# Optimization experiments

Measured on AMD Instinct MI355X. Metric: run time of the kernel, lower is better.

## Reference

```python
"""Hybrid causal decoder trunk: DEPTH layers, each a single pre-RMSNorm mixer sub-layer with three parallel token mixers.

Each layer:
  h = RMSNorm(x)
  p = h @ W_in   (one combined projection; columns partitioned among all mixers plus the merge gates)
  A: short gated convolution   yA = Wout_A( silu(gA) * B * conv3(C * xA) )
  B: DSA-style sparse attention (lightning indexer -> top-k key gather -> softmax attention with QK-norm + rotary), times silu gate, Wout_B
  C: multi-scale causal pooling (windows 2/4/8/16 per channel group, mean minus token), per-group linear, per-channel scale, silu gate, Wout_C
  x = x + W_o( sigmoid(gate_A)*yA + sigmoid(gate_B)*yB + sigmoid(gate_C)*yC )

Input  x: (BATCH, SEQ, D_MODEL) float32.
Output   : (BATCH, SEQ, D_MODEL) residual stream after DEPTH layers.
"""
import jax, jax.numpy as jnp
from jax import lax

D_MODEL = 1024
BATCH = 4
SEQ = 8192
DEPTH = 4

CONV_WIDTH = 512
CONV_KSIZE = 3
ATTN_HEADS = 8
HEAD_DIM = 64
ATTN_WIDTH = ATTN_HEADS * HEAD_DIM
IDX_HEADS = 8
IDX_DIM = 64
INDEX_TOPK = 256
Q_BLOCK = 128
ROPE_THETA = 10000.0
POOL_WINDOWS = (2, 4, 8, 16)
POOL_GROUPS = 4
POOL_WIDTH = 512
POOL_GROUP_DIM = POOL_WIDTH // POOL_GROUPS
N_BRANCHES = 3
RMS_EPS = 1e-6

IN_SPLITS = (CONV_WIDTH, CONV_WIDTH, CONV_WIDTH, CONV_WIDTH,
             ATTN_WIDTH, ATTN_WIDTH, ATTN_WIDTH, ATTN_WIDTH,
             IDX_HEADS * IDX_DIM, IDX_DIM, IDX_HEADS,
             POOL_WIDTH, POOL_WIDTH,
             N_BRANCHES * D_MODEL)
IN_WIDTH = 4 * CONV_WIDTH + 4 * ATTN_WIDTH + IDX_HEADS * IDX_DIM + IDX_DIM + IDX_HEADS + 2 * POOL_WIDTH + N_BRANCHES * D_MODEL


def rms_norm(x, g):
    xf = x.astype(jnp.float32)
    y = xf * lax.rsqrt(jnp.mean(xf * xf, axis=-1, keepdims=True) + RMS_EPS)
    return (y * g.astype(jnp.float32)).astype(x.dtype)


def split_columns(p):
    out = []
    off = 0
    for n in IN_SPLITS:
        out.append(p[..., off:off + n])
        off += n
    return out


def rope_tables(seq_len, dim):
    inv = 1.0 / (ROPE_THETA ** (jnp.arange(0, dim, 2, dtype=jnp.float32) / dim))
    ang = jnp.arange(seq_len, dtype=jnp.float32)[:, None] * inv[None, :]
    return jnp.cos(ang), jnp.sin(ang)


def apply_rope(x, cos, sin):
    xf = x.astype(jnp.float32)
    half = xf.shape[-1] // 2
    x1, x2 = xf[..., :half], xf[..., half:]
    c, s = cos[None, :, None, :], sin[None, :, None, :]
    return jnp.concatenate([x1 * c - x2 * s, x2 * c + x1 * s], axis=-1).astype(x.dtype)


def short_conv_mixer(b, c, xin, gate, conv_w, w_out):
    S = xin.shape[1]
    z = c * xin
    zp = jnp.pad(z, ((0, 0), (CONV_KSIZE - 1, 0), (0, 0)))
    y = conv_w[0] * zp[:, 0:S]
    for j in range(1, CONV_KSIZE):
        y = y + conv_w[j] * zp[:, j:j + S]
    y = b * y * jax.nn.silu(gate)
    return y @ w_out


def sparse_attention_mixer(q, k, v, gate, iq, ik, iw, q_g, k_g, cos, sin, w_out):
    B, S, _ = q.shape
    q = apply_rope(rms_norm(q.reshape(B, S, ATTN_HEADS, HEAD_DIM), q_g), cos, sin)
    k = apply_rope(rms_norm(k.reshape(B, S, ATTN_HEADS, HEAD_DIM), k_g), cos, sin)
    v = v.reshape(B, S, ATTN_HEADS, HEAD_DIM)
    iq = apply_rope(iq.reshape(B, S, IDX_HEADS, IDX_DIM), cos, sin)
    ik = apply_rope(ik[:, :, None, :], cos, sin)[:, :, 0, :]
    top_k = min(INDEX_TOPK, S // 4)
    nb = S // Q_BLOCK

    def to_blocks(a):
        return jnp.swapaxes(a.reshape((B, nb, Q_BLOCK) + a.shape[2:]), 0, 1)

    starts = jnp.arange(nb, dtype=jnp.int32) * Q_BLOCK
    key_pos = jnp.arange(S, dtype=jnp.int32)

    def block_fn(args):
        qb, iqb, iwb, t0 = args
        tq = t0 + jnp.arange(Q_BLOCK, dtype=jnp.int32)
        sc = jnp.einsum('bqhd,bsd->bqhs', iqb, ik).astype(jnp.float32) * (IDX_DIM ** -0.5)
        score = jnp.einsum('bqhs,bqh->bqs', jax.nn.relu(sc), iwb.astype(jnp.float32)) * (IDX_HEADS ** -0.5)
        admissible = key_pos[None, :] <= tq[:, None]
        score = jnp.where(admissible[None], score, -jnp.inf)
        _, idx = lax.top_k(score, top_k)
        valid = idx <= tq[None, :, None]
        k_sel = jax.vmap(lambda kb, ib: kb[ib])(k, idx)
        v_sel = jax.vmap(lambda vb, ib: vb[ib])(v, idx)
        s = jnp.einsum('bqhd,bqkhd->bhqk', qb, k_sel).astype(jnp.float32) * (HEAD_DIM ** -0.5)
        s = jnp.where(valid[:, None], s, -jnp.inf)
        p = jax.nn.softmax(s, axis=-1).astype(v.dtype)
        return jnp.einsum('bhqk,bqkhd->bqhd', p, v_sel)

    o = lax.map(block_fn, (to_blocks(q), to_blocks(iq), to_blocks(iw), starts))
    o = jnp.swapaxes(o, 0, 1).reshape(B, S, ATTN_WIDTH)
    return (o * jax.nn.silu(gate)) @ w_out


def pool_mixer(u, gate, pool_w, pool_scale, w_out):
    B, S, _ = u.shape
    ug = u.reshape(B, S, POOL_GROUPS, POOL_GROUP_DIM)
    cs = jnp.cumsum(ug.astype(jnp.float32), axis=1)
    t = jnp.arange(S)
    means = []
    for gi, w in enumerate(POOL_WINDOWS):
        c = cs[:, :, gi]
        lagged = jnp.pad(c, ((0, 0), (w, 0), (0, 0)))[:, :S]
        cnt = jnp.minimum(t + 1, w).astype(jnp.float32)[None, :, None]
        means.append((c - lagged) / cnt)
    pooled = (jnp.stack(means, axis=2) - ug.astype(jnp.float32)).astype(u.dtype)
    mixed = jnp.einsum('bsgc,gcd->bsgd', pooled, pool_w).reshape(B, S, POOL_WIDTH)
    y = mixed * pool_scale * jax.nn.silu(gate)
    return y @ w_out


def setup_inputs(seed: int = 0) -> dict:
    key = jax.random.key(seed)
    ks = jax.random.split(key, 13)
    f32 = jnp.float32
    L = DEPTH
    return {
        "x": jax.random.normal(ks[0], (BATCH, SEQ, D_MODEL), f32),
        "norm_g": 1.0 + 0.1 * jax.random.normal(ks[1], (L, D_MODEL), f32),
        "w_in": jax.random.normal(ks[2], (L, D_MODEL, IN_WIDTH), f32) * D_MODEL ** -0.5,
        "conv_w": jax.random.normal(ks[3], (L, CONV_KSIZE, CONV_WIDTH), f32) * CONV_KSIZE ** -0.5,
        "w_out_conv": jax.random.normal(ks[4], (L, CONV_WIDTH, D_MODEL), f32) * CONV_WIDTH ** -0.5,
        "q_norm_g": 1.0 + 0.1 * jax.random.normal(ks[5], (L, HEAD_DIM), f32),
        "k_norm_g": 1.0 + 0.1 * jax.random.normal(ks[6], (L, HEAD_DIM), f32),
        "w_out_attn": jax.random.normal(ks[7], (L, ATTN_WIDTH, D_MODEL), f32) * ATTN_WIDTH ** -0.5,
        "pool_w": jax.random.normal(ks[8], (L, POOL_GROUPS, POOL_GROUP_DIM, POOL_GROUP_DIM), f32) * POOL_GROUP_DIM ** -0.5,
        "pool_scale": 1.0 + 0.1 * jax.random.normal(ks[9], (L, POOL_WIDTH), f32),
        "w_out_pool": jax.random.normal(ks[10], (L, POOL_WIDTH, D_MODEL), f32) * POOL_WIDTH ** -0.5,
        "w_o": jax.random.normal(ks[11], (L, D_MODEL, D_MODEL), f32) * D_MODEL ** -0.5,
    }


def reference(x, norm_g, w_in, conv_w, w_out_conv, q_norm_g, k_norm_g, w_out_attn, pool_w, pool_scale, w_out_pool, w_o):
    B, S, D = x.shape
    cos, sin = rope_tables(S, HEAD_DIM)
    for l in range(DEPTH):
        h = rms_norm(x, norm_g[l])
        p = h @ w_in[l]
        (cb, cc, cx, cgate, q, k, v, agate, iq, ik, iw, pu, pgate, mgate) = split_columns(p)
        y_a = short_conv_mixer(cb, cc, cx, cgate, conv_w[l], w_out_conv[l])
        y_b = sparse_attention_mixer(q, k, v, agate, iq, ik, iw, q_norm_g[l], k_norm_g[l], cos, sin, w_out_attn[l])
        y_c = pool_mixer(pu, pgate, pool_w[l], pool_scale[l], w_out_pool[l])
        g = jax.nn.sigmoid(mgate.reshape(B, S, N_BRANCHES, D))
        merged = g[:, :, 0] * y_a + g[:, :, 1] * y_b + g[:, :, 2] * y_c
        x = x + merged @ w_o[l]
    return x
```

## Files before the change

kernel.hip:

```cpp
#include <hip/hip_runtime.h>
#include <hip/hip_cooperative_groups.h>
#include <stdint.h>
#include <stdio.h>
namespace cg = cooperative_groups;

typedef unsigned short u16;
typedef unsigned long long u64;
typedef __attribute__((ext_vector_type(8))) short bf16x8;
typedef __attribute__((ext_vector_type(4))) short s16x4;
typedef __attribute__((ext_vector_type(4))) float f32x4;
typedef __attribute__((ext_vector_type(16))) float f32x16;
typedef __attribute__((ext_vector_type(4))) unsigned u32x4;
typedef __attribute__((ext_vector_type(2))) unsigned u32x2;

#ifndef MEGA
#define MEGA 1
#endif
__device__ __forceinline__ int TID() { int t = threadIdx.x; asm volatile("" : "+v"(t)); return t; }
__device__ __forceinline__ int BID() { int t = blockIdx.x; asm volatile("" : "+s"(t)); return t; }
__device__ __forceinline__ int GDIM() { int t = gridDim.x; asm volatile("" : "+s"(t)); return t; }

constexpr int SEQ = 8192, NBATCH = 4, T = NBATCH * SEQ, DMODEL = 1024, NL = 4, INW = 8776;
constexpr int NPA = 5888;
constexpr int NTHR = 512;
constexpr int LDS_BYTES = 131072;
constexpr float RMS_EPS = 1e-6f;

struct Params {
    const float *x_in, *norm_g, *w_in, *conv_w, *w_out_conv, *q_g, *k_g, *w_out_attn, *pool_w, *pool_scale, *w_out_pool, *w_o;
    float* x; char* ws;
    __device__ __forceinline__ u16* xb() const { return (u16*)(ws + 0ull); }
    __device__ __forceinline__ u16* z() const { return (u16*)(ws + 67108864ull); }
    __device__ __forceinline__ u16* ga() const { return (u16*)(ws + 100663296ull); }
    __device__ __forceinline__ u16* q() const { return (u16*)(ws + 134217728ull); }
    __device__ __forceinline__ u16* k() const { return (u16*)(ws + 167772160ull); }
    __device__ __forceinline__ u16* v() const { return (u16*)(ws + 201326592ull); }
    __device__ __forceinline__ u16* sg() const { return (u16*)(ws + 234881024ull); }
    __device__ __forceinline__ u16* iq() const { return (u16*)(ws + 268435456ull); }
    __device__ __forceinline__ u16* u() const { return (u16*)(ws + 301989888ull); }
    __device__ __forceinline__ u16* sp() const { return (u16*)(ws + 335544320ull); }
    __device__ __forceinline__ u16* ik() const { return (u16*)(ws + 369098752ull); }
    __device__ __forceinline__ float* iw() const { return (float*)(ws + 373293056ull); }
    __device__ __forceinline__ u16* wt_in() const { return (u16*)(ws + 374341632ull); }
    __device__ __forceinline__ u16* wt_mg() const { return (u16*)(ws + 422576128ull); }
    __device__ __forceinline__ u16* wt_oa() const { return (u16*)(ws + 447741952ull); }
    __device__ __forceinline__ u16* wt_ob() const { return (u16*)(ws + 451936256ull); }
    __device__ __forceinline__ u16* wt_oc() const { return (u16*)(ws + 456130560ull); }
    __device__ __forceinline__ u16* wt_o() const { return (u16*)(ws + 460324864ull); }
    __device__ __forceinline__ float* ropec() const { return (float*)(ws + 468713472ull); }
    __device__ __forceinline__ float* ropes() const { return (float*)(ws + 469762048ull); }
    __device__ __forceinline__ float* sumsq() const { return (float*)(ws + 470810624ull); }
    __device__ __forceinline__ u64* mask() const { return (u64*)(ws + 475004928ull); }
    __device__ __forceinline__ u16* scores() const { return (u16*)(ws + 492306432ull); }
    __device__ __forceinline__ u16* stash() const { return scores(); }
    __device__ __forceinline__ u16* merged() const { return q(); }
    __device__ __forceinline__ u16* bin() const { return iq(); }
};
constexpr size_t WS_BAR = 561512448ull;
constexpr size_t WS_NEEDED = WS_BAR + 16384;


__device__ __forceinline__ unsigned cvtpk(float lo, float hi) { unsigned r; asm("v_cvt_pk_bf16_f32 %0, %1, %2" : "=v"(r) : "v"(lo), "v"(hi)); return r; }
__device__ __forceinline__ u16 f2bf(float f) { return (u16)(cvtpk(f, 0.f) & 0xffffu); }
__device__ __forceinline__ float bf2f(u16 b) { return __uint_as_float(((unsigned)b) << 16); }
__device__ __forceinline__ float bflo(unsigned w) { return __uint_as_float(w << 16); }
__device__ __forceinline__ float bfhi(unsigned w) { return __uint_as_float(w & 0xffff0000u); }
__device__ __forceinline__ float siluf(float x) { return x * __builtin_amdgcn_rcpf(1.f + __builtin_amdgcn_exp2f(x * -1.4426950408889634f)); }
__device__ __forceinline__ float sigmf(float x) { return __builtin_amdgcn_rcpf(1.f + __builtin_amdgcn_exp2f(x * -1.4426950408889634f)); }

__device__ __forceinline__ float row_rstd(const float* ssp, int row) {
    const f32x4* q = (const f32x4*)(ssp + (size_t)row * 16);
    const f32x4 a = q[0], b = q[1], c = q[2], d = q[3];
    const float s = ((a[0] + a[1]) + (a[2] + a[3])) + ((b[0] + b[1]) + (b[2] + b[3])) + ((c[0] + c[1]) + (c[2] + c[3])) + ((d[0] + d[1]) + (d[2] + d[3]));
    return __builtin_amdgcn_rsqf(s * (1.f / 1024.f) + RMS_EPS);
}
__device__ __forceinline__ int lc_of_tc(int tc) { int bj = tc >> 7, wc = (tc >> 5) & 3, n = (tc >> 4) & 1, fq = (tc >> 2) & 3, j = tc & 3; return ((wc * 4 + fq) << 4) + bj * 8 + n * 4 + j; }
__device__ __forceinline__ int tc_of_lc(int lc) { int cl = lc >> 4, s = lc & 15, wc = cl >> 2, fq = cl & 3, bj = s >> 3, n = (s >> 2) & 1, j = s & 3; return bj * 128 + wc * 32 + n * 16 + fq * 4 + j; }

__device__ __forceinline__ int src_col_in(int np) {
    int pn = np >> 8, tc = np & 255;
    int bj = tc >> 7, wc = (tc >> 5) & 3, n = (tc >> 4) & 1, fq = (tc >> 2) & 3, j = tc & 3, cl = wc * 4 + fq, s = bj * 8 + n * 4 + j, lc = cl * 16 + s;
    int d = (s < 8) ? (8 * fq + s) : (8 * fq + 32 + (s - 8));
    if (pn < 8) return (s & 3) * 512 + pn * 64 + cl * 4 + (s >> 2);
    if (pn < 12) { int which = (pn - 8) >> 1, head = ((pn - 8) & 1) * 4 + wc; return 2048 + which * 512 + head * 64 + d; }
    if (pn < 14) return 3072 + (pn - 12) * 256 + lc;
    if (pn < 16) return 3584 + (pn - 14) * 256 + lc;
    if (pn < 18) { int head = (pn - 16) * 4 + wc; return 4096 + head * 64 + d; }
    if (pn == 18) { if (wc == 0) return 4608 + d; if (wc == 1 && fq == 0 && s < 8) return 4672 + s; return -1; }
    if (pn < 21) return -2;
    return 5192 + (pn - 21) * 256 + lc;
}

__device__ __forceinline__ void prep_x(const Params& p) {
    const int tid_ = TID(); const int lane = tid_ & 63, gw = BID() * (NTHR / 64) + (tid_ >> 6), nw = GDIM() * (NTHR / 64);
    for (int row = gw; row < T; row += nw) {
        const float4* src = (const float4*)(p.x_in + (size_t)row * DMODEL);
        float ss = 0.f;
#pragma unroll
        for (int i = 0; i < 4; ++i) {
            float4 v = src[i * 64 + lane];
            ss += v.x * v.x + v.y * v.y + v.z * v.z + v.w * v.w;
            u32x2 o; o[0] = cvtpk(v.x, v.y); o[1] = cvtpk(v.z, v.w);
            *(u32x2*)(p.xb() + (size_t)row * DMODEL + (i * 64 + lane) * 4) = o;
        }
#pragma unroll
        for (int m = 32; m >= 1; m >>= 1) ss += __shfl_xor(ss, m);
        if (lane < 16) p.sumsq()[(size_t)row * 16 + lane] = (lane == 0) ? ss : 0.f;
    }
}
__device__ __forceinline__ void prep_rope(const Params& p) {
    const int i0 = BID() * NTHR + TID(), istep = GDIM() * NTHR;
    for (int i = i0; i < SEQ * 32; i += istep) {
        int pos = i >> 5, j = i & 31;
        float inv = 1.0f / powf(10000.0f, (float)(2 * j) / 64.0f);
        float ang = (float)pos * inv;
        p.ropec()[i] = cosf(ang); p.ropes()[i] = sinf(ang);
    }
}
__device__ __forceinline__ void prep_wt(const float* src, int lds_, const float* scale, u16* dst, int K, int NP, int mode, float* tile) {
    const int tid_ = TID(); const int tx = tid_ & 63, ty = tid_ >> 6; const int bid_ = BID(), gdim_ = GDIM();
    const int ntn = NP / 64, ntk = K / 64;
    for (int t = bid_; t < ntn * ntk; t += gdim_) {
        const int n0 = (t / ntk) * 64, k0 = (t % ntk) * 64;
        int np = n0 + tx, col;
        if (mode == 0) col = src_col_in(np);
        else if (mode == 1) col = 5704 + (np & ~255) + lc_of_tc(np & 255);
        else col = (np & ~255) + lc_of_tc(np & 255);
        __syncthreads();
#pragma unroll
        for (int i = 0; i < 8; ++i) { int kk = ty + 8 * i; tile[kk * 65 + tx] = (col >= 0) ? src[(size_t)(k0 + kk) * lds_ + col] : 0.f; }
        __syncthreads();
        const float sc = scale ? scale[k0 + tx] : 1.f;
#pragma unroll
        for (int i = 0; i < 8; ++i) {
            int nn = ty + 8 * i; int npo = n0 + nn;
            bool skip = (mode == 0) && ((npo >> 8) == 19 || (npo >> 8) == 20);
            if (!skip) dst[(size_t)npo * K + k0 + tx] = f2bf(tile[tx * 65 + nn] * sc);
        }
    }
}
__device__ __forceinline__ void prep_fold(const float* win, const float* ng, const float* pw, u16* wt_in) {
// ... 214 lines not shown
                    if (ix < 7) { const int posn = (u.pm * 256 + ((ix + 1) >> 2) * 128 + wr * 64 + ((ix + 1) & 3) * 16 + fr) & (SEQ - 1);
#pragma unroll
                        for (int n = 0; n < 2; ++n) { rcb[n] = *(const f32x4*)(p.ropec() + posn * 32 + 8 * fq + 4 * n); rsb[n] = *(const f32x4*)(p.ropes() + posn * 32 + 8 * fq + 4 * n); } }
                    u16* d = dst + (size_t)row * pitch + head * 64 + 8 * fq;
                    *(u32x4*)d = o0; *(u32x4*)(d + 32) = o1; }
            }
        } else {
            u16* dst; int cb; int kind;
            if (pn < 14) { dst = p.v(); cb = (pn - 12) * 256; kind = 0; }
            else if (pn < 16) { dst = p.sg(); cb = (pn - 14) * 256; kind = 1; }
            else if (pn < 21) { dst = p.u(); cb = (pn - 19) * 256; kind = 0; }
            else { dst = p.sp(); cb = (pn - 21) * 256; kind = 2; }
            f32x4 sc[2][2];
#pragma unroll
            for (int bj = 0; bj < 2; ++bj)
#pragma unroll
                for (int n = 0; n < 2; ++n) sc[bj][n] = (kind == 2) ? *(const f32x4*)(p.pool_scale + l * 512 + cb + 16 * cl + bj * 8 + n * 4) : (f32x4){1.f, 1.f, 1.f, 1.f};
            ROWS_LOOP { const int row = ROW_OF; const float rs = rsa[ai * 4 + m];
#pragma unroll
                for (int bj = 0; bj < 2; ++bj) { f32x4 v0 = acc[ai][bj][m][0] * rs, v1 = acc[ai][bj][m][1] * rs;
                    if (kind >= 1) {
#pragma unroll
                        for (int j = 0; j < 4; ++j) { v0[j] = siluf(v0[j]) * sc[bj][0][j]; v1[j] = siluf(v1[j]) * sc[bj][1][j]; } }
                    u32x4 w; w[0] = cvtpk(v0[0], v0[1]); w[1] = cvtpk(v0[2], v0[3]); w[2] = cvtpk(v1[0], v1[1]); w[3] = cvtpk(v1[2], v1[3]);
                    *(u32x4*)(dst + (size_t)row * 512 + cb + 16 * cl + bj * 8) = w; } }
        }
    }
};
__device__ __forceinline__ void phase_in(const Params& p, int l, char* shm) {
    pg8::Gemm g{p.xb(), p.wt_in() + (size_t)l * NPA * 1024, T, NPA, 1024};
    pg8::StaticOrder S; S.init(T, NPA, GDIM(), BID());
    EpiIn E{p, l};
    pg8::gemm_phase((PG8_LAS unsigned char*)shm, g, S, E);
}
__device__ __forceinline__ void phase_mix(const Params& p, int l) {
    const float* cw = p.conv_w + l * 3 * 512;
    constexpr int RUN = 16;
    const int nitem = (T / RUN) * 256;
    const int it0 = BID() * NTHR + TID(), itstep = GDIM() * NTHR;
    for (int it = it0; it < nitem; it += itstep) {
        const int cp = it & 255, c = cp * 2, t0 = (it >> 8) * RUN, pos0 = t0 & (SEQ - 1);
        {
            const float w00 = cw[c], w01 = cw[c + 1], w10 = cw[512 + c], w11 = cw[513 + c], w20 = cw[1024 + c], w21 = cw[1025 + c];
            unsigned zr[RUN + 2], gr[RUN];
#pragma unroll
            for (int i = 0; i < RUN + 2; ++i) zr[i] = (pos0 + i - 2 >= 0) ? *(const unsigned*)(p.z() + (size_t)(t0 + i - 2) * 512 + c) : 0u;
#pragma unroll
            for (int i = 0; i < RUN; ++i) gr[i] = *(const unsigned*)(p.ga() + (size_t)(t0 + i) * 512 + c);
#pragma unroll
            for (int i = 0; i < RUN; ++i) {
                const float y0 = (w00 * bflo(zr[i]) + w10 * bflo(zr[i + 1]) + w20 * bflo(zr[i + 2])) * bflo(gr[i]);
                const float y1 = (w01 * bfhi(zr[i]) + w11 * bfhi(zr[i + 1]) + w21 * bfhi(zr[i + 2])) * bfhi(gr[i]);
                *(unsigned*)(p.ga() + (size_t)(t0 + i) * 512 + c) = cvtpk(y0, y1);
            }
        }
        {
            const int win = 2 << (c >> 7);
            unsigned ur[RUN + 15], gr[RUN];
#pragma unroll
            for (int i = 0; i < RUN + 15; ++i) ur[i] = (i >= 16 - win && pos0 + i - 15 >= 0) ? *(const unsigned*)(p.u() + (size_t)(t0 + i - 15) * 512 + c) : 0u;
#pragma unroll
            for (int i = 0; i < RUN; ++i) gr[i] = *(const unsigned*)(p.sp() + (size_t)(t0 + i) * 512 + c);
            float s0 = 0.f, s1 = 0.f;
#pragma unroll
            for (int i = 0; i < 15; ++i) { s0 += bflo(ur[i]); s1 += bfhi(ur[i]); }
#pragma unroll
            for (int i = 0; i < RUN; ++i) {
                const int pos = pos0 + i;
                const float u0 = bflo(ur[i + 15]), u1 = bfhi(ur[i + 15]);
                s0 += u0; s1 += u1;
                const float ic = __builtin_amdgcn_rcpf((float)min(pos + 1, win));
                *(unsigned*)(p.sp() + (size_t)(t0 + i) * 512 + c) = cvtpk((s0 * ic - u0) * bflo(gr[i]), (s1 * ic - u1) * bfhi(gr[i]));
                unsigned wo = 0u;
#pragma unroll
                for (int g = 0; g < 4; ++g) if (win == (2 << g)) wo = ur[i + 15 - ((2 << g) - 1)];
                s0 -= bflo(wo); s1 -= bfhi(wo);
            }
        }
    }
}

__device__ __forceinline__ int crow(int r, int hi) { return (r & 3) + 8 * (r >> 2) + 4 * hi; }
__device__ __forceinline__ size_t sc_base(int qb) { return (size_t)32768 * qb * (qb + 1); }
__device__ __forceinline__ void phase_indexer(const Params& p, int b) {
    const int tid_ = TID(); const int wid = tid_ >> 6, lane = tid_ & 63, ql = lane & 15, fq = lane >> 4; const int bid_ = BID(), gdim_ = GDIM();
    constexpr int NSTEP = 64 * 65;
    const int f0 = (int)(((long)bid_ * NSTEP) / gdim_), f1 = (int)(((long)(bid_ + 1) * NSTEP) / gdim_);
    int qcur = -1;
    bf16x8 bq[8][2]; float wv[8]; u16* srow = nullptr; int qloc = 0;
#pragma unroll
    for (int h = 0; h < 8; ++h) { wv[h] = 0.f; bq[h][0] = bq[h][1] = (bf16x8){0, 0, 0, 0, 0, 0, 0, 0}; }
    const u16* ikb = p.ik() + ((size_t)b * SEQ + ql) * 64 + fq * 8;
    for (int f = f0; f < f1; ++f) {
        int q = (int)((sqrtf(4.f * f + 1.f) - 1.f) * 0.5f);
        while ((q + 1) * (q + 2) <= f) ++q;
        while (q * (q + 1) > f) --q;
        const int tt = f - q * (q + 1);
        if (q != qcur) {
            qcur = q; qloc = q * 128 + wid * 16 + ql;
            const size_t row = (size_t)b * SEQ + qloc;
#pragma unroll
            for (int h = 0; h < 8; ++h)
#pragma unroll
                for (int kc = 0; kc < 2; ++kc) bq[h][kc] = *(const bf16x8*)(p.iq() + row * 512 + h * 64 + kc * 32 + fq * 8);
            const f32x4 x = *(const f32x4*)(p.iw() + row * 8), y = *(const f32x4*)(p.iw() + row * 8 + 4);
            wv[0] = x[0]; wv[1] = x[1]; wv[2] = x[2]; wv[3] = x[3]; wv[4] = y[0]; wv[5] = y[1]; wv[6] = y[2]; wv[7] = y[3];
            const int a = q >> 1;
            srow = p.scores() + sc_base(a) + (size_t)(qloc - a * 256) * (256 * (a + 1));
        }
        const int key0 = tt * 64;
        bf16x8 ka[4][2];
#pragma unroll
        for (int kg = 0; kg < 4; ++kg)
#pragma unroll
            for (int kc = 0; kc < 2; ++kc) ka[kg][kc] = *(const bf16x8*)(ikb + (size_t)(key0 + kg * 16) * 64 + kc * 32);
        const bool band = (key0 + 63 > q * 128 + wid * 16);
#pragma unroll
        for (int kg = 0; kg < 4; ++kg) {
            f32x4 sacc = (f32x4){0.f, 0.f, 0.f, 0.f};
#pragma unroll
            for (int h = 0; h < 8; ++h) {
                f32x4 c = (f32x4){0.f, 0.f, 0.f, 0.f};
                c = __builtin_amdgcn_mfma_f32_16x16x32_bf16(ka[kg][0], bq[h][0], c, 0, 0, 0);
                c = __builtin_amdgcn_mfma_f32_16x16x32_bf16(ka[kg][1], bq[h][1], c, 0, 0, 0);
#pragma unroll
                for (int j = 0; j < 4; ++j) sacc[j] = __builtin_fmaf(wv[h], __builtin_fmaxf(c[j], 0.f), sacc[j]);
            }
            const int kb = key0 + kg * 16 + fq * 4;
            if (band) {
#pragma unroll
                for (int j = 0; j < 4; ++j) if (kb + j > qloc) sacc[j] = -INFINITY;
            }
            union { _Float16 h[4]; u32x2 v; } pk;
            pk.h[0] = (_Float16)sacc[0]; pk.h[1] = (_Float16)sacc[1]; pk.h[2] = (_Float16)sacc[2]; pk.h[3] = (_Float16)sacc[3];
            *(u32x2*)(srow + kb) = pk.v;
        }
    }
}

__device__ __forceinline__ size_t mk_base(int qb) { return (size_t)512 * qb * (qb + 1); }
constexpr size_t MASK_WORDS_PER_BATCH = 540672;
__device__ __forceinline__ unsigned f16key(unsigned h) { return (h & 0x8000u) ? (~h & 0xffffu) : (h | 0x8000u); }
__device__ __forceinline__ void hist_scan(const unsigned* h, int lane, unsigned target, int& bin, unsigned& above, unsigned& inbin) {
    const u32x4 a = *(const u32x4*)(h + 4 * lane), b = *(const u32x4*)(h + 256 + 4 * lane), c = *(const u32x4*)(h + 512 + 4 * lane), d = *(const u32x4*)(h + 768 + 4 * lane);
    const unsigned h0 = a[0] + b[0] + c[0] + d[0], h1 = a[1] + b[1] + c[1] + d[1], h2 = a[2] + b[2] + c[2] + d[2], h3 = a[3] + b[3] + c[3] + d[3];
    const unsigned tot = h0 + h1 + h2 + h3;
    unsigned x = tot;
#pragma unroll
    for (int dd = 1; dd < 64; dd <<= 1) { const unsigned y = __shfl_down(x, dd); if (lane + dd < 64) x += y; }
    const unsigned ab = x - tot, c3 = ab + h3, c2 = c3 + h2, c1 = c2 + h1, c0 = c1 + h0;
    int fb = -1; unsigned fa = 0, fc = 0;
    if (ab < target && c3 >= target) { fb = 4 * lane + 3; fa = ab; fc = h3; }
    else if (c3 < target && c2 >= target) { fb = 4 * lane + 2; fa = c3; fc = h2; }
    else if (c2 < target && c1 >= target) { fb = 4 * lane + 1; fa = c2; fc = h1; }
    else if (c1 < target && c0 >= target) { fb = 4 * lane; fa = c1; fc = h0; }
    const u64 m = __ballot(fb >= 0); const int src = (m == 0) ? 0 : (__ffsll((unsigned long long)m) - 1);
    bin = __shfl(fb, src); above = __shfl(fa, src); inbin = __shfl(fc, src);
}
__device__ __forceinline__ unsigned f16key2(unsigned w) { const unsigned sg = (w >> 15) & 0x00010001u; return w ^ (((sg << 15) - sg) | 0x80008000u); }
__device__ __forceinline__ void phase_select(const Params& p, int b, char* shm) {
    const int tid_ = TID(); const int wid = __builtin_amdgcn_readfirstlane(tid_ >> 6), lane = tid_ & 63;
    const int gw = BID() * 8 + wid, nw = GDIM() * 8;
    unsigned* hist = (unsigned*)shm + wid * 1152;
    const int hsubi = (lane >> 4) * 256, dummyi = 1024 + lane;
    typedef unsigned short us2 __attribute__((ext_vector_type(2)));
#define ROW_T(i_) ({ const int kq_ = (i_) / nw; ((mirror && (kq_ & 1)) ? (kq_ * nw + (nw - 1 - ((i_) - kq_ * nw))) : (i_)); })
#define ROW_LOAD(t_) do { const int qb_ = (t_) >> 8, ntr_ = 2 * (((t_) >> 7) + 1), nch_ = (ntr_ + 7) >> 3; \
        const u16* sr_ = p.scores() + sc_base(qb_) + (size_t)((t_) - qb_ * 256) * (256 * (qb_ + 1)); \
        _Pragma("unroll") for (int c = 0; c < 16; ++c) { raw[c] = (u32x4){0u, 0u, 0u, 0u}; if (c < nch_) { if (lane < 8 * (ntr_ - 8 * c)) raw[c] = *(const u32x4*)(sr_ + 512 * c + 8 * lane); } } } while (0)
    const bool mirror = (SEQ % (2 * nw)) == 0;
    u32x4 raw[16];
    if (gw < SEQ) { const int t0_ = ROW_T(gw); ROW_LOAD(t0_); }
    for (int i = gw; i < SEQ; i += nw) {
        const int t = ROW_T(i);
        const int qb = t >> 8, ntile = 4 * (qb + 1), ntr = 2 * ((t >> 7) + 1);
        const int nch = (ntr + 7) >> 3, nchw = (ntile + 7) >> 3;
        unsigned char* mrow = (unsigned char*)(p.mask() + (size_t)b * MASK_WORDS_PER_BATCH + mk_base(qb) + (size_t)(t - qb * 256) * ntile);
        unsigned key[16][4];
#pragma unroll
        for (int c = 0; c < 16; ++c) {
            const bool valid = (c < nch) && (lane < 8 * (ntr - 8 * c));
#pragma unroll
            for (int r = 0; r < 4; ++r) key[c][r] = valid ? f16key2(raw[c][r]) : 0u;
        }
        if (i + nw < SEQ) { const int tn_ = ROW_T(i + nw); ROW_LOAD(tn_); }
        unsigned thrm1 = 0x03ffu, thr = 0x0400u; int need = 0; bool fast = true;
        if (t >= 256) {
            us2 a1 = (us2){0, 0}, a2 = (us2){0, 0};
#pragma unroll
            for (int c = 0; c < 16; ++c) {
                if (c < nch) {
#pragma unroll
                    for (int r = 0; r < 4; ++r) { const us2 kk = __builtin_bit_cast(us2, key[c][r]);
                        const us2 tmx = __builtin_elementwise_max(a1, kk), tmn = __builtin_elementwise_min(a1, kk); a1 = tmx; a2 = __builtin_elementwise_max(a2, tmn); }
                }
            }
            unsigned Lb = min((unsigned)a2[0], (unsigned)a2[1]);
#pragma unroll
            for (int m_ = 32; m_ >= 1; m_ >>= 1) Lb = min(Lb, (unsigned)__shfl_xor((int)Lb, m_));
            Lb = __builtin_amdgcn_readfirstlane(Lb);
            const u32x4 z4 = (u32x4){0u, 0u, 0u, 0u};
#pragma unroll
            for (int c = 0; c < 4; ++c) *(u32x4*)(hist + c * 256 + 4 * lane) = z4;
#pragma unroll
            for (int c = 0; c < 16; ++c) {
                if (c < nch) {
#pragma unroll
                    for (int r = 0; r < 4; ++r) { const unsigned kk = key[c][r]; const unsigned lo = kk & 0xffffu, hi = kk >> 16;
                        atomicAdd(hist + ((lo >= Lb) ? (hsubi + (int)(lo >> 8)) : dummyi), 1u);
                        atomicAdd(hist + ((hi >= Lb) ? (hsubi + (int)(hi >> 8)) : dummyi), 1u); }
                }
            }
            asm volatile("s_waitcnt lgkmcnt(0)" ::: "memory");
            int B1; unsigned ab1, in1;
            hist_scan(hist, lane, 256u, B1, ab1, in1);
            asm volatile("s_waitcnt lgkmcnt(0)" ::: "memory");
#pragma unroll
            for (int c = 0; c < 4; ++c) *(u32x4*)(hist + c * 256 + 4 * lane) = z4;
#pragma unroll
            for (int c = 0; c < 16; ++c) {
                if (c < nch) {
#pragma unroll
                    for (int r = 0; r < 4; ++r) { const unsigned kk = key[c][r]; const unsigned lo = kk & 0xffffu, hi = kk >> 16;
                        const bool ml = ((lo >> 8) == (unsigned)B1) && (lo >= Lb), mh = ((hi >> 8) == (unsigned)B1) && (hi >= Lb);
                        if (__any(ml || mh)) { if (ml) atomicAdd(hist + hsubi + (int)(lo & 255u), 1u); if (mh) atomicAdd(hist + hsubi + (int)(hi & 255u), 1u); } }
                }
            }
            asm volatile("s_waitcnt lgkmcnt(0)" ::: "memory");
            int B2; unsigned ab2, in2;
            hist_scan(hist, lane, 256u - ab1, B2, ab2, in2);
            asm volatile("s_waitcnt lgkmcnt(0)" ::: "memory");
            thr = __builtin_amdgcn_readfirstlane(((unsigned)B1 << 8) | (unsigned)B2);
            need = __builtin_amdgcn_readfirstlane(256 - (int)(ab1 + ab2));
            const int neq = __builtin_amdgcn_readfirstlane((int)in2);
            fast = (need == neq);
            thrm1 = thr - 1u;
        }
        if (fast) {
#pragma unroll
            for (int c = 0; c < 16; ++c) {
                if (c < nchw) {
                    unsigned m = 0u;
#pragma unroll
                    for (int ii = 7; ii >= 0; --ii) { const unsigned kk = key[c][ii >> 1]; const unsigned kv = (ii & 1) ? (kk >> 16) : (kk & 0xffffu); m = m + m + ((kv > thrm1) ? 1u : 0u); }
                    if (64 * c + lane < 8 * ntile) mrow[64 * c + lane] = (unsigned char)m;
                }
            }
        } else {
            int base = 0;
#pragma unroll 1
            for (int c = 0; c < 16; ++c) {
// ... 208 lines not shown
    }
};
struct EpiGate {
    static constexpr bool DUPOK = false;
    const Params& p; int l; int br;
    __device__ __forceinline__ void operator()(const acc_t& acc, const pg8::Unit& u, int ui, int wr, int wc, int fr, int fq) const {
        const float* ssq = p.sumsq() + (size_t)(l & 1) * T * 16;
        const int tid_ = TID();
        const u32x4* st = (const u32x4*)(p.stash() + (size_t)(u.pm * 4 + u.pn) * 65536);
        const int cl = wc * 4 + fq;
        __shared__ float s_rstd[256];
        { if (tid_ < 256) s_rstd[tid_] = row_rstd(ssq, u.pm * 256 + tid_); __syncthreads(); }
        float rsa[8];
#pragma unroll
        for (int ix = 0; ix < 8; ++ix) rsa[ix] = s_rstd[(ix >> 2) * 128 + wr * 64 + (ix & 3) * 16 + fr];
        const char* stp = (const char*)st + (size_t)tid_ * 16;
        char* mpp = (char*)(p.merged() + (size_t)(u.pm * 256 + wr * 64 + fr) * 1024 + u.pn * 256 + 16 * cl);
        u32x4 yb = *(const u32x4*)stp, ob = (br > 0) ? *(const u32x4*)mpp : (u32x4){0u, 0u, 0u, 0u};
        ROWS_LOOP { const int ix = ai * 4 + m; const float rs = rsa[ix];
#pragma unroll
            for (int bj = 0; bj < 2; ++bj) { const f32x4 v0 = acc[ai][bj][m][0] * rs, v1 = acc[ai][bj][m][1] * rs;
                float r[8];
                r[0] = sigmf(v0[0]) * bflo(yb[0]); r[1] = sigmf(v0[1]) * bfhi(yb[0]); r[2] = sigmf(v0[2]) * bflo(yb[1]); r[3] = sigmf(v0[3]) * bfhi(yb[1]);
                r[4] = sigmf(v1[0]) * bflo(yb[2]); r[5] = sigmf(v1[1]) * bfhi(yb[2]); r[6] = sigmf(v1[2]) * bflo(yb[3]); r[7] = sigmf(v1[3]) * bfhi(yb[3]);
                if (br > 0) {
#pragma unroll
                    for (int e = 0; e < 4; ++e) { r[2 * e] += bflo(ob[e]); r[2 * e + 1] += bfhi(ob[e]); } }
                u32x4 wo; wo[0] = cvtpk(r[0], r[1]); wo[1] = cvtpk(r[2], r[3]); wo[2] = cvtpk(r[4], r[5]); wo[3] = cvtpk(r[6], r[7]);
                const char* stn = stp + 8192; char* mpn = (bj == 0) ? (mpp + 16) : (mpp - 16 + ((ix == 3) ? 80 : 16) * 2048);
                asm volatile("" : "+v"(stn), "+v"(mpn));
                if (!(ix == 7 && bj == 1)) { yb = *(const u32x4*)stn; if (br > 0) ob = *(const u32x4*)mpn; }
                *(u32x4*)mpp = wo;
                stp = stn; mpp = mpn; } }
    }
};
__device__ __forceinline__ void phase_merge(const Params& p, int l, char* shm) {
    pg8::RowOrder S{4, 512, GDIM(), BID()};
    for (int br = 0; br < 3; ++br) {
        const u16* Ain = br == 0 ? p.ga() : (br == 1 ? p.bin() : p.sp());
        const u16* Wy = (br == 0 ? p.wt_oa() : (br == 1 ? p.wt_ob() : p.wt_oc())) + (size_t)l * 1024 * 512;
        { pg8::Gemm g{Ain, Wy, T, 1024, 512}; EpiStash E{p.stash()}; pg8::gemm_phase((PG8_LAS unsigned char*)shm, g, S, E); }
        { pg8::Gemm g{p.xb(), p.wt_mg() + (size_t)l * 3072 * 1024 + (size_t)br * 1024 * 1024, T, 1024, 1024}; EpiGate E{p, l, br}; pg8::gemm_phase((PG8_LAS unsigned char*)shm, g, S, E); }
    }
}

struct EpiOut {
    static constexpr bool DUPOK = false;
    const Params& p; int l;
    __device__ __forceinline__ void operator()(const acc_t& acc, const pg8::Unit& u, int ui, int wr, int wc, int fr, int fq) const {
        const float* xsrc = (l == 0) ? p.x_in : p.x;
        const int cl = wc * 4 + fq;
        f32x4 xb0[2], xb1[2];
#pragma unroll
        for (int bj = 0; bj < 2; ++bj) { const size_t o = (size_t)(u.pm * 256 + wr * 64 + fr) * 1024 + u.pn * 256 + 16 * cl + bj * 8; xb0[bj] = *(const f32x4*)(xsrc + o); xb1[bj] = *(const f32x4*)(xsrc + o + 4); }
        ROWS_LOOP { const int row = ROW_OF; const int ix = ai * 4 + m; float ss = 0.f;
            f32x4 x0[2], x1[2];
#pragma unroll
            for (int bj = 0; bj < 2; ++bj) { x0[bj] = xb0[bj] + acc[ai][bj][m][0]; x1[bj] = xb1[bj] + acc[ai][bj][m][1]; }
            if (ix < 7) { const int rown = u.pm * 256 + ((ix + 1) >> 2) * 128 + wr * 64 + ((ix + 1) & 3) * 16 + fr;
#pragma unroll
                for (int bj = 0; bj < 2; ++bj) { const size_t o = (size_t)rown * 1024 + u.pn * 256 + 16 * cl + bj * 8; xb0[bj] = *(const f32x4*)(xsrc + o); xb1[bj] = *(const f32x4*)(xsrc + o + 4); } }
#pragma unroll
            for (int bj = 0; bj < 2; ++bj) { const size_t o = (size_t)row * 1024 + u.pn * 256 + 16 * cl + bj * 8;
                *(f32x4*)(p.x + o) = x0[bj]; *(f32x4*)(p.x + o + 4) = x1[bj];
                if (l < NL - 1) { u32x4 w; w[0] = cvtpk(x0[bj][0], x0[bj][1]); w[1] = cvtpk(x0[bj][2], x0[bj][3]); w[2] = cvtpk(x1[bj][0], x1[bj][1]); w[3] = cvtpk(x1[bj][2], x1[bj][3]); *(u32x4*)(p.xb() + o) = w;
#pragma unroll
                    for (int j = 0; j < 4; ++j) ss += x0[bj][j] * x0[bj][j] + x1[bj][j] * x1[bj][j]; } }
            if (l < NL - 1) { ss += __shfl_xor(ss, 16); ss += __shfl_xor(ss, 32); if (fq == 0) p.sumsq()[(size_t)((l + 1) & 1) * T * 16 + (size_t)row * 16 + u.pn * 4 + wc] = ss; } }
    }
};
__device__ __forceinline__ void phase_out(const Params& p, int l, char* shm) {
    pg8::RowOrder S{4, 512, GDIM(), BID()};
    pg8::Gemm g{p.merged(), p.wt_o() + (size_t)l * 1024 * 1024, T, 1024, 1024};
    EpiOut E{p, l};
    pg8::gemm_phase((PG8_LAS unsigned char*)shm, g, S, E);
}

enum { PH_PREP0 = 0, PH_IN, PH_MIX, PH_IDX, PH_SEL, PH_ATTN, PH_MERGE, PH_OUT };
template <int PH> __global__ __launch_bounds__(NTHR) void k_phase(Params p, int l, int b) {
    extern __shared__ __attribute__((aligned(16))) char shm[];
    if (PH == PH_PREP0) phase_prep0(p, shm);
    if (PH == PH_IN) phase_in(p, l, shm);
    if (PH == PH_MIX) phase_mix(p, l);
    if (PH == PH_IDX) phase_indexer(p, b);
    if (PH == PH_SEL) phase_select(p, b, shm);
    if (PH == PH_ATTN) phase_attn(p, shm);
    if (PH == PH_MERGE) phase_merge(p, l, shm);
    if (PH == PH_OUT) phase_out(p, l, shm);
}

#define XB_TMO      128
#define XB_XCNT(j)  (256  + 64 * (j))
#define XB_XSUB(j)  (1280 + 64 * (j))
#define XB_XGEN(j)  (2304 + 64 * (j))
#define XB_TOP      3328
#define XB_TOPGEN   3392
#define XCD_BAR_WORDS 3456
#define XB_SPIN_CAP (1u << 22)
#define LAS __attribute__((address_space(3)))
__device__ __forceinline__ unsigned xb_ld(unsigned* p)              { return __hip_atomic_load(p, __ATOMIC_RELAXED, __HIP_MEMORY_SCOPE_AGENT); }
__device__ __forceinline__ unsigned xb_add(unsigned* p, unsigned v) { return __hip_atomic_fetch_add(p, v, __ATOMIC_RELAXED, __HIP_MEMORY_SCOPE_AGENT); }
__device__ __forceinline__ unsigned xb_xcc_id() { return (unsigned)__builtin_amdgcn_s_getreg((3 << 11) | 20) & 0xFu; }
#define XB_SPIN(cond, bar) do { unsigned _sp = 0; while (cond) { __builtin_amdgcn_s_sleep(1); \
    if ((++_sp & 255u) == 0u) { if (xb_ld(&(bar)[XB_TMO])) break; if (_sp > XB_SPIN_CAP) { atomicAdd(&(bar)[XB_TMO], 1u); break; } } } } while (0)
struct XcdBarrier { unsigned* bar; unsigned x; volatile LAS unsigned* st; };
__device__ __forceinline__ XcdBarrier xcd_barrier_post(unsigned* bar, volatile LAS unsigned* st) {
    XcdBarrier b; b.bar = bar; b.x = xb_xcc_id(); b.st = st;
    if (threadIdx.x == 0) (void)xb_add(&bar[XB_XCNT(b.x)], 1u);
    return b;
}
__device__ __forceinline__ void xcd_barrier_complete(unsigned* bar, unsigned x, unsigned& nloc, unsigned& nx) {
    const unsigned G = gridDim.x * gridDim.y * gridDim.z;
    unsigned sum, cnt, mine, sp = 0u;
    for (;;) {
        sum = 0u; cnt = 0u; mine = 0u;
#pragma unroll
        for (unsigned j = 0; j < 16; ++j) { const unsigned c = xb_ld(&bar[XB_XCNT(j)]); sum += c; cnt += (c > 0u) ? 1u : 0u; mine = (j == x) ? c : mine; }
        if (sum == G) break;
        __builtin_amdgcn_s_sleep(1);
        if ((++sp & 255u) == 0u) { if (xb_ld(&bar[XB_TMO])) break; if (sp > XB_SPIN_CAP) { atomicAdd(&bar[XB_TMO], 1u); break; } }
    }
    nloc = mine > 0u ? mine : 1u; nx = cnt > 0u ? cnt : 1u;
}
__device__ __forceinline__ void xcd_barrier(const XcdBarrier& b) {
    asm volatile("s_waitcnt vmcnt(0)" ::: "memory");
    __syncthreads();
    if (threadIdx.x == 0) {
        unsigned* bar = b.bar;
        __builtin_amdgcn_s_waitcnt(0);
        unsigned nloc = b.st[0], nx = b.st[1];
        if (nloc == 0u) { xcd_barrier_complete(bar, b.x, nloc, nx); b.st[0] = nloc; b.st[1] = nx; }
        const unsigned old = xb_add(&bar[XB_XSUB(b.x)], 1u);
        const unsigned gen = old / nloc;
        if (old + 1u == (gen + 1u) * nloc) {
            __builtin_amdgcn_fence(__ATOMIC_RELEASE, "agent");
            asm volatile("s_waitcnt vmcnt(0)" ::: "memory");
            const unsigned og = xb_add(&bar[XB_TOP], 1u);
            const unsigned tg = og / nx;
            if (og + 1u == (tg + 1u) * nx) xb_add(&bar[XB_TOPGEN], 1u);
            else XB_SPIN(xb_ld(&bar[XB_TOPGEN]) == tg, bar);
            __builtin_amdgcn_fence(__ATOMIC_ACQUIRE, "agent");
            xb_add(&bar[XB_XGEN(b.x)], 1u);
            asm volatile("s_waitcnt vmcnt(0)" ::: "memory");
        } else {
            XB_SPIN(xb_ld(&bar[XB_XGEN(b.x)]) == gen, bar);
            __builtin_amdgcn_fence(__ATOMIC_ACQUIRE, "agent");
            asm volatile("s_waitcnt vmcnt(0)" ::: "memory");
        }
    }
    __syncthreads();
}

#if MEGA
typedef const __attribute__((address_space(4))) Params* kparams_t;
__device__ __forceinline__ Params load_params(kparams_t k) {
    Params q; q.x_in = k->x_in; q.norm_g = k->norm_g; q.w_in = k->w_in; q.conv_w = k->conv_w; q.w_out_conv = k->w_out_conv; q.q_g = k->q_g; q.k_g = k->k_g; q.w_out_attn = k->w_out_attn;
    q.pool_w = k->pool_w; q.pool_scale = k->pool_scale; q.w_out_pool = k->w_out_pool; q.w_o = k->w_o; q.x = k->x; q.ws = k->ws; return q; }
#define PHP(q) kparams_t kq_##q = kp; asm volatile("" : "+s"(kq_##q)); const Params q = load_params(kq_##q);
__global__ __launch_bounds__(NTHR) void k_mega(Params p_unused) {
    extern __shared__ __attribute__((aligned(16))) char shm[];
    cg::grid_group grid = cg::this_grid();
    kparams_t kp = (kparams_t)__builtin_amdgcn_kernarg_segment_ptr();
    __shared__ uint4 xb_words;
    if (threadIdx.x == 0) xb_words = make_uint4(0u, 0u, 0u, 0u);
    __syncthreads();
    const XcdBarrier xb = xcd_barrier_post((unsigned*)(kp->ws + WS_BAR), (volatile LAS unsigned*)&xb_words);

#ifndef SK_PREP
        { PHP(p) phase_prep0(p, shm); }
#endif
#ifdef DUP_PREP
        { PHP(p) phase_prep0(p, shm); }
#endif

    grid.sync();
    for (int l = 0; l < NL; ++l) {

#ifndef SK_IN
        { PHP(p) phase_in(p, l, shm); }
#endif
#ifdef DUP_IN
        { PHP(p) phase_in(p, l, shm); }
#endif

        xcd_barrier(xb);

#ifndef SK_MIX
        { PHP(p) phase_mix(p, l); }
#endif

        for (int b = 0; b < NBATCH; ++b) {

#ifndef SK_IDX
        { PHP(p) phase_indexer(p, b); }
#endif
#ifdef DUP_IDX
        { PHP(p) phase_indexer(p, b); }
#endif

            xcd_barrier(xb);

#ifndef SK_SEL
        { PHP(p) phase_select(p, b, shm); }
#endif
#ifdef DUP_SEL
        { PHP(p) phase_select(p, b, shm); }
#endif

            xcd_barrier(xb);
        }

#ifndef SK_ATTN
        { PHP(p) phase_attn(p, shm); }
#endif
#ifdef DUP_ATTN
        { PHP(p) phase_attn(p, shm); }
#endif

        xcd_barrier(xb);

#ifndef SK_MERGE
        { PHP(p) phase_merge(p, l, shm); }
#endif
#ifdef DUP_MERGE
        { PHP(p) phase_merge(p, l, shm); }
#endif

        xcd_barrier(xb);

#ifndef SK_OUT
        { PHP(p) phase_out(p, l, shm); }
#endif

        xcd_barrier(xb);
    }
}
#endif

static Params make_params(void* const* d_in, void* d_out, void* d_ws) {
    Params p{};
    p.x_in = (const float*)d_in[0]; p.norm_g = (const float*)d_in[1]; p.w_in = (const float*)d_in[2]; p.conv_w = (const float*)d_in[3];
    p.w_out_conv = (const float*)d_in[4]; p.q_g = (const float*)d_in[5]; p.k_g = (const float*)d_in[6]; p.w_out_attn = (const float*)d_in[7];
    p.pool_w = (const float*)d_in[8]; p.pool_scale = (const float*)d_in[9]; p.w_out_pool = (const float*)d_in[10]; p.w_o = (const float*)d_in[11];
    p.x = (float*)d_out; p.ws = (char*)d_ws;
    return p;
}

extern "C" void kernel_launch(void* const* d_in, const int* in_sizes, int n_in, void* d_out, int out_size, void* d_ws, size_t ws_size, hipStream_t stream) {
    if (ws_size < WS_NEEDED) { fprintf(stderr, "workspace too small: %zu < %zu\n", ws_size, (size_t)WS_NEEDED); return; }
    Params p = make_params(d_in, d_out, d_ws);
    static int grid = 0;
    if (!grid) { int dev = 0, cus = 0; hipGetDevice(&dev); hipDeviceGetAttribute(&cus, hipDeviceAttributeMultiprocessorCount, dev); if (cus <= 0 || cus > 256) cus = 256; grid = (cus / 8) * 8; }
#if MEGA
    static bool attr = false;
    if (!attr) { hipFuncSetAttribute((const void*)k_mega, hipFuncAttributeMaxDynamicSharedMemorySize, LDS_BYTES); attr = true; }
    hipMemsetAsync((char*)d_ws + WS_BAR, 0, 16384, stream);
    void* args[] = {&p};
    hipError_t e = hipLaunchCooperativeKernel((void*)k_mega, dim3(grid), dim3(NTHR), args, LDS_BYTES, stream);
    if (e != hipSuccess) fprintf(stderr, "cooperative launch failed: %s\n", hipGetErrorString(e));
#else
    static bool attr = false;
    if (!attr) {
        hipFuncSetAttribute((const void*)k_phase<PH_PREP0>, hipFuncAttributeMaxDynamicSharedMemorySize, LDS_BYTES);
        hipFuncSetAttribute((const void*)k_phase<PH_IN>, hipFuncAttributeMaxDynamicSharedMemorySize, LDS_BYTES);
        hipFuncSetAttribute((const void*)k_phase<PH_MIX>, hipFuncAttributeMaxDynamicSharedMemorySize, LDS_BYTES);
        hipFuncSetAttribute((const void*)k_phase<PH_IDX>, hipFuncAttributeMaxDynamicSharedMemorySize, LDS_BYTES);
        hipFuncSetAttribute((const void*)k_phase<PH_SEL>, hipFuncAttributeMaxDynamicSharedMemorySize, LDS_BYTES);
        hipFuncSetAttribute((const void*)k_phase<PH_ATTN>, hipFuncAttributeMaxDynamicSharedMemorySize, LDS_BYTES);
        hipFuncSetAttribute((const void*)k_phase<PH_MERGE>, hipFuncAttributeMaxDynamicSharedMemorySize, LDS_BYTES);
        hipFuncSetAttribute((const void*)k_phase<PH_OUT>, hipFuncAttributeMaxDynamicSharedMemorySize, LDS_BYTES);
        attr = true;
    }
#define LAUNCH(PH, l, b) hipLaunchKernelGGL(k_phase<PH>, dim3(grid), dim3(NTHR), LDS_BYTES, stream, p, l, b)
    LAUNCH(PH_PREP0, 0, 0);
    for (int l = 0; l < NL; ++l) {
        LAUNCH(PH_IN, l, 0);
        LAUNCH(PH_MIX, l, 0);
        for (int b = 0; b < NBATCH; ++b) { LAUNCH(PH_IDX, l, b); LAUNCH(PH_SEL, l, b); }
        LAUNCH(PH_ATTN, l, 0);
        LAUNCH(PH_MERGE, l, 0);
        LAUNCH(PH_OUT, l, 0);
    }
#endif
}
```

Before: 8.127 ms.

## Double-buffer indexer scores to overlap indexer and top-k select across batches

```diff
diff --git a/kernel.hip b/kernel.hip
--- a/kernel.hip
+++ b/kernel.hip
@@ -30,33 +30,35 @@
     const float *x_in, *norm_g, *w_in, *conv_w, *w_out_conv, *q_g, *k_g, *w_out_attn, *pool_w, *pool_scale, *w_out_pool, *w_o;
     float* x; char* ws;
     __device__ __forceinline__ u16* xb() const { return (u16*)(ws + 0ull); }
-    __device__ __forceinline__ u16* z() const { return (u16*)(ws + 67108864ull); }
-    __device__ __forceinline__ u16* ga() const { return (u16*)(ws + 100663296ull); }
-    __device__ __forceinline__ u16* q() const { return (u16*)(ws + 134217728ull); }
-    __device__ __forceinline__ u16* k() const { return (u16*)(ws + 167772160ull); }
-    __device__ __forceinline__ u16* v() const { return (u16*)(ws + 201326592ull); }
-    __device__ __forceinline__ u16* sg() const { return (u16*)(ws + 234881024ull); }
-    __device__ __forceinline__ u16* iq() const { return (u16*)(ws + 268435456ull); }
-    __device__ __forceinline__ u16* u() const { return (u16*)(ws + 301989888ull); }
-    __device__ __forceinline__ u16* sp() const { return (u16*)(ws + 335544320ull); }
-    __device__ __forceinline__ u16* ik() const { return (u16*)(ws + 369098752ull); }
-    __device__ __forceinline__ float* iw() const { return (float*)(ws + 373293056ull); }
-    __device__ __forceinline__ u16* wt_in() const { return (u16*)(ws + 374341632ull); }
-    __device__ __forceinline__ u16* wt_mg() const { return (u16*)(ws + 422576128ull); }
-    __device__ __forceinline__ u16* wt_oa() const { return (u16*)(ws + 447741952ull); }
-    __device__ __forceinline__ u16* wt_ob() const { return (u16*)(ws + 451936256ull); }
-    __device__ __forceinline__ u16* wt_oc() const { return (u16*)(ws + 456130560ull); }
-    __device__ __forceinline__ u16* wt_o() const { return (u16*)(ws + 460324864ull); }
-    __device__ __forceinline__ float* ropec() const { return (float*)(ws + 468713472ull); }
-    __device__ __forceinline__ float* ropes() const { return (float*)(ws + 469762048ull); }
-    __device__ __forceinline__ float* sumsq() const { return (float*)(ws + 470810624ull); }
-    __device__ __forceinline__ u64* mask() const { return (u64*)(ws + 475004928ull); }
-    __device__ __forceinline__ u16* scores() const { return (u16*)(ws + 492306432ull); }
+    __device__ __forceinline__ u16* ga() const { return (u16*)(ws + 67108864ull); }
+    __device__ __forceinline__ u16* q() const { return (u16*)(ws + 100663296ull); }
+    __device__ __forceinline__ u16* k() const { return (u16*)(ws + 134217728ull); }
+    __device__ __forceinline__ u16* v() const { return (u16*)(ws + 167772160ull); }
+    __device__ __forceinline__ u16* sg() const { return (u16*)(ws + 201326592ull); }
+    __device__ __forceinline__ u16* iq() const { return (u16*)(ws + 234881024ull); }
+    __device__ __forceinline__ u16* sp() const { return (u16*)(ws + 268435456ull); }
+    __device__ __forceinline__ u16* z() const { return (u16*)(ws + 301989888ull); }
+    __device__ __forceinline__ u16* u() const { return (u16*)(ws + 335544320ull); }
+    __device__ __forceinline__ u16* zuspare() const { return (u16*)(ws + 369098752ull); }
+    __device__ __forceinline__ u16* ik() const { return (u16*)(ws + 371195904ull); }
+    __device__ __forceinline__ float* iw() const { return (float*)(ws + 375390208ull); }
+    __device__ __forceinline__ u16* wt_in() const { return (u16*)(ws + 376438784ull); }
+    __device__ __forceinline__ u16* wt_mg() const { return (u16*)(ws + 424673280ull); }
+    __device__ __forceinline__ u16* wt_oa() const { return (u16*)(ws + 449839104ull); }
+    __device__ __forceinline__ u16* wt_ob() const { return (u16*)(ws + 454033408ull); }
+    __device__ __forceinline__ u16* wt_oc() const { return (u16*)(ws + 458227712ull); }
+    __device__ __forceinline__ u16* wt_o() const { return (u16*)(ws + 462422016ull); }
+    __device__ __forceinline__ float* ropec() const { return (float*)(ws + 470810624ull); }
+    __device__ __forceinline__ float* ropes() const { return (float*)(ws + 471859200ull); }
+    __device__ __forceinline__ float* sumsq() const { return (float*)(ws + 472907776ull); }
+    __device__ __forceinline__ u64* mask() const { return (u64*)(ws + 477102080ull); }
+    __device__ __forceinline__ u16* scores() const { return (u16*)(ws + 494403584ull); }
+    __device__ __forceinline__ u16* scores2() const { return z(); }
     __device__ __forceinline__ u16* stash() const { return scores(); }
     __device__ __forceinline__ u16* merged() const { return q(); }
     __device__ __forceinline__ u16* bin() const { return iq(); }
 };
-constexpr size_t WS_BAR = 561512448ull;
+constexpr size_t WS_BAR = 563609600ull;
 constexpr size_t WS_NEEDED = WS_BAR + 16384;
 
 
@@ -437,7 +439,7 @@
 
 __device__ __forceinline__ int crow(int r, int hi) { return (r & 3) + 8 * (r >> 2) + 4 * hi; }
 __device__ __forceinline__ size_t sc_base(int qb) { return (size_t)32768 * qb * (qb + 1); }
-__device__ __forceinline__ void phase_indexer(const Params& p, int b) {
+__device__ __forceinline__ void phase_indexer(const Params& p, int b, u16* scbuf) {
     const int tid_ = TID(); const int wid = tid_ >> 6, lane = tid_ & 63, ql = lane & 15, fq = lane >> 4; const int bid_ = BID(), gdim_ = GDIM();
     constexpr int NSTEP = 64 * 65;
     const int f0 = (int)(((long)bid_ * NSTEP) / gdim_), f1 = (int)(((long)(bid_ + 1) * NSTEP) / gdim_);
@@ -461,7 +463,7 @@
             const f32x4 x = *(const f32x4*)(p.iw() + row * 8), y = *(const f32x4*)(p.iw() + row * 8 + 4);
             wv[0] = x[0]; wv[1] = x[1]; wv[2] = x[2]; wv[3] = x[3]; wv[4] = y[0]; wv[5] = y[1]; wv[6] = y[2]; wv[7] = y[3];
             const int a = q >> 1;
-            srow = p.scores() + sc_base(a) + (size_t)(qloc - a * 256) * (256 * (a + 1));
+            srow = scbuf + sc_base(a) + (size_t)(qloc - a * 256) * (256 * (a + 1));
         }
         const int key0 = tt * 64;
         bf16x8 ka[4][2];
@@ -513,7 +515,7 @@
     bin = __shfl(fb, src); above = __shfl(fa, src); inbin = __shfl(fc, src);
 }
 __device__ __forceinline__ unsigned f16key2(unsigned w) { const unsigned sg = (w >> 15) & 0x00010001u; return w ^ (((sg << 15) - sg) | 0x80008000u); }
-__device__ __forceinline__ void phase_select(const Params& p, int b, char* shm) {
+__device__ __forceinline__ void phase_select(const Params& p, int b, char* shm, const u16* scbuf) {
     const int tid_ = TID(); const int wid = __builtin_amdgcn_readfirstlane(tid_ >> 6), lane = tid_ & 63;
     const int gw = BID() * 8 + wid, nw = GDIM() * 8;
     unsigned* hist = (unsigned*)shm + wid * 1152;
@@ -521,7 +523,7 @@
     typedef unsigned short us2 __attribute__((ext_vector_type(2)));
 #define ROW_T(i_) ({ const int kq_ = (i_) / nw; ((mirror && (kq_ & 1)) ? (kq_ * nw + (nw - 1 - ((i_) - kq_ * nw))) : (i_)); })
 #define ROW_LOAD(t_) do { const int qb_ = (t_) >> 8, ntr_ = 2 * (((t_) >> 7) + 1), nch_ = (ntr_ + 7) >> 3; \
-        const u16* sr_ = p.scores() + sc_base(qb_) + (size_t)((t_) - qb_ * 256) * (256 * (qb_ + 1)); \
+        const u16* sr_ = scbuf + sc_base(qb_) + (size_t)((t_) - qb_ * 256) * (256 * (qb_ + 1)); \
         _Pragma("unroll") for (int c = 0; c < 16; ++c) { raw[c] = (u32x4){0u, 0u, 0u, 0u}; if (c < nch_) { if (lane < 8 * (ntr_ - 8 * c)) raw[c] = *(const u32x4*)(sr_ + 512 * c + 8 * lane); } } } while (0)
     const bool mirror = (SEQ % (2 * nw)) == 0;
     u32x4 raw[16];
@@ -896,8 +898,8 @@
     if (PH == PH_PREP0) phase_prep0(p, shm);
     if (PH == PH_IN) phase_in(p, l, shm);
     if (PH == PH_MIX) phase_mix(p, l);
-    if (PH == PH_IDX) phase_indexer(p, b);
-    if (PH == PH_SEL) phase_select(p, b, shm);
+    if (PH == PH_IDX) phase_indexer(p, b, p.scores());
+    if (PH == PH_SEL) phase_select(p, b, shm, p.scores());
     if (PH == PH_ATTN) phase_attn(p, shm);
     if (PH == PH_MERGE) phase_merge(p, l, shm);
     if (PH == PH_OUT) phase_out(p, l, shm);
@@ -999,31 +1001,16 @@
 
         xcd_barrier(xb);
 
-#ifndef SK_MIX
-        { PHP(p) phase_mix(p, l); }
-#endif
-
-        for (int b = 0; b < NBATCH; ++b) {
-
-#ifndef SK_IDX
-        { PHP(p) phase_indexer(p, b); }
-#endif
-#ifdef DUP_IDX
-        { PHP(p) phase_indexer(p, b); }
-#endif
-
-            xcd_barrier(xb);
-
-#ifndef SK_SEL
-        { PHP(p) phase_select(p, b, shm); }
-#endif
-#ifdef DUP_SEL
-        { PHP(p) phase_select(p, b, shm); }
-#endif
-
-            xcd_barrier(xb);
-        }
-
+        { PHP(p) phase_mix(p, l); phase_indexer(p, 0, p.scores()); }
+        xcd_barrier(xb);
+        { PHP(p) phase_indexer(p, 1, p.scores2()); phase_select(p, 0, shm, p.scores()); }
+        xcd_barrier(xb);
+        { PHP(p) phase_indexer(p, 2, p.scores()); phase_select(p, 1, shm, p.scores2()); }
+        xcd_barrier(xb);
+        { PHP(p) phase_indexer(p, 3, p.scores2()); phase_select(p, 2, shm, p.scores()); }
+        xcd_barrier(xb);
+        { PHP(p) phase_select(p, 3, shm, p.scores2()); }
+        xcd_barrier(xb);
 #ifndef SK_ATTN
         { PHP(p) phase_attn(p, shm); }
 #endif
```

Result: no change. 7.997 ms (-1.6%).
